# Kernel tuning notes

Hardware: AMD Instinct MI355X
Metric: run time of the kernel (lower is better)

The kernel has to match this reference:

```python
import jax
import jax.numpy as jnp
from jax import lax

D_MODEL = 1024
BATCH = 4
SEQ = 8192
DEPTH = 2

GRID_W = 64
CTX_LEN = 256
N_GROUPS = 4
GROUP_W = D_MODEL // N_GROUPS
MIX_W = N_GROUPS * GROUP_W

GLA_HEADS = 4
GLA_DK = GROUP_W // (2 * GLA_HEADS)
GLA_DV = GROUP_W // GLA_HEADS
GLA_RANK = 16
GLA_GATE_NORMALIZER = 16.0
GLA_LOG_DECAY_MIN = -1.0
GLA_CHUNK = 64

POOL_WINDOWS = (2, 4, 8, 16)
POOL_CH = GROUP_W // len(POOL_WINDOWS)

SGU_CHUNK = 128
SGU_HEADS = 4
SGU_HD = GROUP_W // SGU_HEADS

CONV_WIDTH = 31
FFN_HIDDEN = 2816
FFN_CONV = 3

GLA_QK = GLA_HEADS * GLA_DK
COLS_A = 2 * GLA_QK + 2 * GROUP_W + 2 * GLA_RANK
COLS_B = GROUP_W
COLS_C = 2 * GROUP_W
COLS_D = 2 * GROUP_W
IN_COLS = COLS_A + COLS_B + COLS_C + COLS_D
MIX_SPLITS = (COLS_A, COLS_A + COLS_B, COLS_A + COLS_B + COLS_C)
GLA_SPLITS = (GLA_QK, 2 * GLA_QK, 2 * GLA_QK + GROUP_W, 2 * GLA_QK + 2 * GROUP_W,
              2 * GLA_QK + 2 * GROUP_W + GLA_RANK)

ALPHA = (2 * DEPTH) ** 0.25
BETA = (8 * DEPTH) ** -0.25
EPS = 1e-6


def _norm(x):
    x32 = x.astype(jnp.float32)
    mu = jnp.mean(x32, axis=-1, keepdims=True)
    var = jnp.mean(jnp.square(x32 - mu), axis=-1, keepdims=True)
    return ((x32 - mu) * lax.rsqrt(var + EPS)).astype(x.dtype)


def layer_norm(x, w, b):
    return _norm(x) * w + b


def modulate(x, shift, scale):
    return _norm(x) * (1 + scale) + shift


def split_heads(t, h):
    b, l, _ = t.shape
    return t.reshape(b, l, h, -1).transpose(0, 2, 1, 3)


def merge_heads(t):
    b, h, l, d = t.shape
    return t.transpose(0, 2, 1, 3).reshape(b, l, h * d)


def _to_chunks(t):
    b, h, l, d = t.shape
    return t.reshape(b, h, l // GLA_CHUNK, GLA_CHUNK, d)


def gla_chunk_summaries(k, v, g):
    cum = jnp.cumsum(g, axis=3)
    cum_last = cum[:, :, :, -1, :]
    k_dec = k * jnp.exp(cum_last[:, :, :, None, :] - cum)
    kv = jnp.einsum('bhncd,bhnce->bhnde', k_dec, v)
    return cum, kv, jnp.exp(cum_last)


def gla_chunk_states(kv, decay, s0):
    def step(s, inp):
        kv_n, dec_n = inp
        return dec_n[..., None] * s + kv_n, s
    s_fin, s_start = lax.scan(step, s0, (jnp.moveaxis(kv, 2, 0), jnp.moveaxis(decay, 2, 0)))
    return jnp.moveaxis(s_start, 0, 2), s_fin


def gla_scan(q, k, v, g, s0):
    b, h, l, dv = v.shape
    q, k, v, g = (_to_chunks(t) for t in (q, k, v, g))
    cum, kv, decay = gla_chunk_summaries(k, v, g)
    s_start, s_fin = gla_chunk_states(kv, decay, s0)
    q_in = q * jnp.exp(cum)
    k_in = k * jnp.exp(-cum)
    tri = jnp.tril(jnp.ones((GLA_CHUNK, GLA_CHUNK), dtype=bool))
    a = jnp.where(tri, jnp.einsum('bhncd,bhnsd->bhncs', q_in, k_in), 0.0)
    o = jnp.einsum('bhncs,bhnse->bhnce', a, v) + jnp.einsum('bhncd,bhnde->bhnce', q_in, s_start)
    return o.reshape(b, h, l, dv), s_fin


def gla_final_state(k, v, g, s0):
    _, kv, decay = gla_chunk_summaries(_to_chunks(k), _to_chunks(v), _to_chunks(g))
    _, s_fin = gla_chunk_states(kv, decay, s0)
    return s_fin


def gla_log_decay(z_low, w_up, b_up):
    logit = z_low @ w_up + b_up
    return jnp.maximum(jax.nn.log_sigmoid(logit) / GLA_GATE_NORMALIZER, GLA_LOG_DECAY_MIN)


def gla_mixer(za_lat, za_ctx, w_gate, b_gate, norm_w, with_ctx_out):
    def prep(za):
        q, k, v, r, low_f, low_b = jnp.split(za.astype(jnp.float32), GLA_SPLITS, axis=-1)
        q = split_heads(q, GLA_HEADS) * GLA_DK ** -0.5
        k = split_heads(k, GLA_HEADS)
        v = split_heads(v, GLA_HEADS)
        g_f = split_heads(gla_log_decay(low_f, w_gate[0], b_gate[0]), GLA_HEADS)
        g_b = split_heads(gla_log_decay(low_b, w_gate[1], b_gate[1]), GLA_HEADS)
        return q, k, v, r, g_f, g_b

    def readout(o, r, dtype):
        o = o * lax.rsqrt(jnp.mean(jnp.square(o), axis=-1, keepdims=True) + EPS)
        return (merge_heads(o) * norm_w * jax.nn.silu(r)).astype(dtype)

    flip = lambda t: jnp.flip(t, axis=2)
    s0 = jnp.zeros((za_ctx.shape[0], GLA_HEADS, GLA_DK, GLA_DV), jnp.float32)
    qc, kc, vc, rc, gfc, gbc = prep(za_ctx)
    if with_ctx_out:
        oc_f, s_f = gla_scan(qc, kc, vc, gfc, s0)
        oc_b, s_b = gla_scan(flip(qc), flip(kc), flip(vc), flip(gbc), s0)
        y_ctx = readout(oc_f + flip(oc_b), rc, za_ctx.dtype)
    else:
        s_f = gla_final_state(kc, vc, gfc, s0)
        s_b = gla_final_state(flip(kc), flip(vc), flip(gbc), s0)
        y_ctx = None
    q, k, v, r, g_f, g_b = prep(za_lat)
    o_f, _ = gla_scan(q, k, v, g_f, s_f)
    o_b, _ = gla_scan(flip(q), flip(k), flip(v), flip(g_b), s_b)
    return readout(o_f + flip(o_b), r, za_lat.dtype), y_ctx


def pool_mixer(zb, pool_w, pool_scale):
    b, l, _ = zb.shape
    x32 = zb.astype(jnp.float32)
    cs = jnp.concatenate([jnp.zeros((b, 1, GROUP_W), jnp.float32), jnp.cumsum(x32, axis=1)], axis=1)
    t = jnp.arange(l)
    outs = []
    for gi, w in enumerate(POOL_WINDOWS):
        lo = jnp.clip(t - w // 2, 0, l)
        hi = jnp.clip(t + w - w // 2, 0, l)
        sl = slice(gi * POOL_CH, (gi + 1) * POOL_CH)
        mean = (cs[:, hi, sl] - cs[:, lo, sl]) / (hi - lo).astype(jnp.float32)[None, :, None]
        outs.append(mean - x32[:, :, sl])
    y = jnp.stack(outs, axis=2).astype(zb.dtype)
    y = jnp.einsum('blgc,gcd->blgd', y, pool_w).reshape(b, l, GROUP_W)
    return y * pool_scale


def sgu_mixer(zc, sgu_w, sgu_b, ln_w, ln_b):
    z = jax.nn.gelu(zc)
    u, v = jnp.split(z, 2, axis=-1)
    v = layer_norm(v, ln_w, ln_b)
    b, l, _ = v.shape
    vh = v.reshape(b, l // SGU_CHUNK, SGU_CHUNK, SGU_HEADS, SGU_HD)
    s = jnp.einsum('hts,bnshd->bnthd', sgu_w, vh) + sgu_b.T[:, :, None]
    return u * s.reshape(b, l, GROUP_W)


def conv_module(zd, conv_w, conv_b, ln_w, ln_b):
    a, g = jnp.split(zd, 2, axis=-1)
    y = a * jax.nn.sigmoid(g)
    y = lax.conv_general_dilated(y, conv_w[:, None, :], window_strides=(1,),
                                 padding=[(CONV_WIDTH // 2, CONV_WIDTH // 2)],
                                 dimension_numbers=('NWC', 'WIO', 'NWC'),
                                 feature_group_count=GROUP_W) + conv_b
    return jax.nn.silu(layer_norm(y, ln_w, ln_b))


def conv_ffn(h, w_up, conv_w, w_down, rows, width):
    b, l, _ = h.shape
    u = (h @ w_up).reshape(b, rows, width, 2 * FFN_HIDDEN)
    u = lax.conv_general_dilated(u, conv_w[:, :, None, :], window_strides=(1, 1), padding='SAME',
                                 dimension_numbers=('NHWC', 'HWIO', 'NHWC'),
                                 feature_group_count=2 * FFN_HIDDEN)
    a, g = jnp.split(u.reshape(b, l, 2 * FFN_HIDDEN), 2, axis=-1)
    return (jax.nn.silu(g) * a) @ w_down


def token_mixer(h_lat, h_ctx, w_in, gla_w_gate, gla_b_gate, gla_norm_w, pool_w, pool_scale,
                sgu_w, sgu_b, sgu_ln_w, sgu_ln_b, cm_conv_w, cm_conv_b, cm_ln_w, cm_ln_b, w_out,
                with_ctx_out):
    def other_groups(z):
        _, zb, zc, zd = jnp.split(z, MIX_SPLITS, axis=-1)
        return [pool_mixer(zb, pool_w, pool_scale),
                sgu_mixer(zc, sgu_w, sgu_b, sgu_ln_w, sgu_ln_b),
                conv_module(zd, cm_conv_w, cm_conv_b, cm_ln_w, cm_ln_b)]
    z_lat = h_lat @ w_in
    z_ctx = h_ctx @ (w_in if with_ctx_out else w_in[:, :COLS_A])
    ya_lat, ya_ctx = gla_mixer(z_lat[..., :COLS_A], z_ctx[..., :COLS_A],
                               gla_w_gate, gla_b_gate, gla_norm_w, with_ctx_out)
    y_lat = jnp.concatenate([ya_lat] + other_groups(z_lat), axis=-1) @ w_out
    y_ctx = (jnp.concatenate([ya_ctx] + other_groups(z_ctx), axis=-1) @ w_out) if with_ctx_out else None
    return y_lat, y_ctx


def setup_inputs(seed: int = 0) -> dict:
    key = jax.random.key(seed)
    ks = jax.random.split(key, 26)

    def nrm(k, shape, scale):
        return jax.random.normal(k, shape, jnp.float32) * scale

    return {
        'x': nrm(ks[0], (BATCH, SEQ, D_MODEL), 1.0),
        'c': nrm(ks[1], (BATCH, D_MODEL), 1.0),
        'ctx': nrm(ks[2], (BATCH, CTX_LEN, D_MODEL), 1.0),
        'c_ctx': nrm(ks[3], (D_MODEL,), 1.0),
        'w_mod': nrm(ks[4], (DEPTH, D_MODEL, 6 * D_MODEL), 0.5 * D_MODEL ** -0.5),
        'b_mod': nrm(ks[5], (DEPTH, 6 * D_MODEL), 0.02),
        'w_in': nrm(ks[6], (DEPTH, D_MODEL, IN_COLS), D_MODEL ** -0.5),
        'gla_w_gate': nrm(ks[7], (DEPTH, 2, GLA_RANK, GLA_QK), GLA_RANK ** -0.5),
        'gla_b_gate': nrm(ks[8], (DEPTH, 2, GLA_QK), 0.02),
        'gla_norm_w': 1.0 + nrm(ks[9], (DEPTH, GROUP_W), 0.02),
        'pool_w': nrm(ks[10], (DEPTH, len(POOL_WINDOWS), POOL_CH, POOL_CH), POOL_CH ** -0.5),
        'pool_scale': 1.0 + nrm(ks[11], (DEPTH, GROUP_W), 0.02),
        'sgu_w': nrm(ks[12], (DEPTH, SGU_HEADS, SGU_CHUNK, SGU_CHUNK), SGU_CHUNK ** -0.5),
        'sgu_b': 1.0 + nrm(ks[13], (DEPTH, SGU_HEADS, SGU_CHUNK), 0.02),
        'sgu_ln_w': 1.0 + nrm(ks[14], (DEPTH, GROUP_W), 0.02),
        'sgu_ln_b': nrm(ks[15], (DEPTH, GROUP_W), 0.02),
        'cm_conv_w': nrm(ks[16], (DEPTH, CONV_WIDTH, GROUP_W), CONV_WIDTH ** -0.5),
        'cm_conv_b': nrm(ks[17], (DEPTH, GROUP_W), 0.02),
        'cm_ln_w': 1.0 + nrm(ks[18], (DEPTH, GROUP_W), 0.02),
        'cm_ln_b': nrm(ks[19], (DEPTH, GROUP_W), 0.02),
        'w_out': nrm(ks[20], (DEPTH, MIX_W, D_MODEL), BETA * MIX_W ** -0.5),
        'ffn_w_up': nrm(ks[21], (DEPTH, D_MODEL, 2 * FFN_HIDDEN), D_MODEL ** -0.5),
        'ffn_conv_w': nrm(ks[22], (DEPTH, FFN_CONV, FFN_CONV, 2 * FFN_HIDDEN), 1.0 / FFN_CONV),
        'ffn_w_down': nrm(ks[23], (DEPTH, FFN_HIDDEN, D_MODEL), BETA * FFN_HIDDEN ** -0.5),
        'post_ln_w': 1.0 + nrm(ks[24], (DEPTH, 2, D_MODEL), 0.02),
        'post_ln_b': nrm(ks[25], (DEPTH, 2, D_MODEL), 0.02),
    }


def reference(x, c, ctx, c_ctx, w_mod, b_mod, w_in, gla_w_gate, gla_b_gate, gla_norm_w,
              pool_w, pool_scale, sgu_w, sgu_b, sgu_ln_w, sgu_ln_b, cm_conv_w, cm_conv_b,
              cm_ln_w, cm_ln_b, w_out, ffn_w_up, ffn_conv_w, ffn_w_down, post_ln_w, post_ln_b):
    rows = x.shape[1] // GRID_W
    ctx_len = ctx.shape[1]
    sc = jax.nn.silu(c)
    sc_ctx = jax.nn.silu(c_ctx)
# ... rest of the reference not shown
```

## Files before the change

kernel.hip:

```cpp
#include <hip/hip_runtime.h>
#include <hip/hip_cooperative_groups.h>
#include <cstdio>
#include <cstdint>
namespace cg = cooperative_groups;

#ifndef PROBE_REP
#define PROBE_REP 0
#define PROBE_PH -1
#define PROBE_PH2 -1
#endif
#ifndef MK_COOP
#define MK_COOP 1
#endif

#define DEVI __device__ __forceinline__
#define LAS __attribute__((address_space(3)))
typedef unsigned short bf16_t;
typedef short bf16x8 __attribute__((ext_vector_type(8)));
typedef float f32x4 __attribute__((ext_vector_type(4)));
typedef float f32x2 __attribute__((ext_vector_type(2)));
typedef unsigned u32x4 __attribute__((ext_vector_type(4)));
typedef unsigned u32x2 __attribute__((ext_vector_type(2)));

constexpr int DM = 1024, SEQ = 8192, CTXL = 256, NLAT = 32768, NCTX = 1024, ROWS = 33792;
// ... 202 lines not shown
        cur = nxt; cA = nA; cB = nB; ++ui;
    }
    PG8_WAIT_V(0);
    if (wr == 0) PG8_BAR;
    PG8_BAR;
#undef PG8_SA
#undef PG8_SB
#undef PG8_STAGE
#undef PG8_LDA
#undef PG8_LDB
#undef PG8_MMA
#undef PG8_WAIT_V
#undef PG8_WAIT_L
#undef PG8_BAR
#undef PG8_SCHED
}
}

DEVI void transpose_tile(int wave, float* tile, const float* src, int ld_src, int k0, int n0s, int nvalid, bf16_t* dst, int ld_dst, int n0d, int k0d) {
    const int tid = my_tid_w(wave);
    { const int nn = tid & 63; const int col = n0s + nn; const bool ok = col < nvalid; const int colc = ok ? col : 0;
        float v[8];
#pragma unroll
        for (int i = 0; i < 8; ++i) v[i] = src[(size_t)(k0 + i * 8 + (tid >> 6)) * ld_src + colc];
#pragma unroll
        for (int i = 0; i < 8; ++i) tile[(i * 8 + (tid >> 6)) * 65 + nn] = ok ? v[i] : 0.f; }
    __syncthreads();
#pragma unroll
    for (int i = 0; i < 8; ++i) { const int nn = i * 8 + (tid >> 6), kk = tid & 63; dst[(size_t)(n0d + nn) * ld_dst + k0d + kk] = f2bf(tile[kk * 65 + nn]); }
    __syncthreads();
}

DEVI void mods_item(float* lf, const Params& p, int item) {
    const int tid = my_tid_w(p.wave); const int l = item / 96, cgp = item % 96;
    float* s = lf;
    float* red = lf + 5120;
    for (int i = tid; i < 5120; i += 512) { const int r = i >> 10, k = i & 1023; const float v = (r < 4) ? p.c[r * 1024 + k] : p.c_ctx[k]; s[i] = siluf_(v); }
    __syncthreads();
    const int cc = tid & 63, kg = tid >> 6; const int col = cgp * 64 + cc;
    const float* W = p.w_mod + (size_t)l * 1024 * 6144 + col;
    float a0 = 0.f, a1 = 0.f, a2 = 0.f, a3 = 0.f, a4 = 0.f;
#pragma unroll 8
    for (int k = kg * 128; k < kg * 128 + 128; ++k) { const float w = W[(size_t)k * 6144];
        a0 += s[k] * w; a1 += s[1024 + k] * w; a2 += s[2048 + k] * w; a3 += s[3072 + k] * w; a4 += s[4096 + k] * w; }
    red[(kg * 5 + 0) * 64 + cc] = a0; red[(kg * 5 + 1) * 64 + cc] = a1; red[(kg * 5 + 2) * 64 + cc] = a2; red[(kg * 5 + 3) * 64 + cc] = a3; red[(kg * 5 + 4) * 64 + cc] = a4;
    __syncthreads();
    if (tid < 320) { const int r = tid >> 6, c2 = tid & 63; float sum = p.b_mod[l * 6144 + cgp * 64 + c2];
#pragma unroll
        for (int q = 0; q < 8; ++q) sum += red[(q * 5 + r) * 64 + c2];
        ((float*)(p.ws + OFF_MODS))[(l * 5 + r) * 6144 + cgp * 64 + c2] = sum; }
    __syncthreads();
}

__constant__ int c_cu0[5] = {0, 5, 10, 14, 18};
__constant__ int c_cnu[5] = {5, 5, 4, 4, 4};

DEVI void prep_phase(unsigned char* lds, const Params& p) {
    float* lf = (float*)lds;
    const int T_IN = 16 * 36, T_OUT = 256, T_UP = 16 * 88, T_DN = 44 * 16, T_L = T_IN + T_OUT + T_UP + T_DN;
    const int N_MODS = 192, N_TR = 2 * T_L, N_SGU = 32, N_POOL = 8;
    const int total = N_MODS + N_TR + N_SGU + N_POOL;
    for (int item = blockIdx.x; item < total; item += gridDim.x) {
        if (item < N_MODS) { mods_item(lf, p, item); continue; }
        int it = item - N_MODS;
        if (it < N_TR) {
            const int l = it / T_L; int r = it % T_L;
            if (r < T_IN) { const int kt = r / 36, ntl = r % 36;
                transpose_tile(p.wave, lf, p.w_in + (size_t)l * 1024 * 2080, 2080, kt * 64, ntl * 64, 2080, (bf16_t*)(p.ws + OFF_WIN) + (size_t)l * 2304 * 1024, 1024, ntl * 64, kt * 64); continue; }
            r -= T_IN;
            if (r < T_OUT) { const int kt = r / 16, ntl = r % 16;
                transpose_tile(p.wave, lf, p.w_out + (size_t)l * 1024 * 1024, 1024, kt * 64, ntl * 64, 1024, (bf16_t*)(p.ws + OFF_WOUT) + (size_t)l * 1024 * 1024, 1024, ntl * 64, kt * 64); continue; }
            r -= T_OUT;
            if (r < T_UP) { const int kt = r / 88, ntl = r % 88; const int n0d = ntl * 64; const int unit = n0d >> 8, sgn = (n0d >> 7) & 1, j0 = n0d & 127;
                transpose_tile(p.wave, lf, p.ffn_w_up + (size_t)l * 1024 * 5632, 5632, kt * 64, sgn * FH + unit * 128 + j0, 5632, (bf16_t*)(p.ws + OFF_WUP) + (size_t)l * 5632 * 1024, 1024, n0d, kt * 64); continue; }
            r -= T_UP;
            { const int kt = r / 16, ntl = r % 16;
                transpose_tile(p.wave, lf, p.ffn_w_down + (size_t)l * FH * 1024, 1024, kt * 64, ntl * 64, 1024, (bf16_t*)(p.ws + OFF_WDN) + (size_t)l * 1024 * FH, FH, ntl * 64, kt * 64); continue; }
        }
        it -= N_TR;
        if (it < N_SGU) { bf16_t* d = (bf16_t*)(p.ws + OFF_SGUW); const int base = it * 4096;
            const int t0 = my_tid_w(p.wave); float v[8];
#pragma unroll
            for (int i = 0; i < 8; ++i) v[i] = p.sgu_w[base + i * 512 + t0];
#pragma unroll
            for (int i = 0; i < 8; ++i) d[base + i * 512 + t0] = f2bf(v[i]);
            continue; }
        it -= N_SGU;
        { transpose_tile(p.wave, lf, p.pool_w + (size_t)it * 4096, 64, 0, 0, 64, (bf16_t*)(p.ws + OFF_POOLW) + (size_t)it * 4096, 64, 0, 0); }
    }
}

DEVI void ln_phase(int wave, const float* srcL, const float* srcC, int nrows, const float* lnw, const float* lnb, float* dstX, float* dstOut, const float* mods, int soff, bf16_t* H) {
    const int lane = my_lane(); int wid = wave; asm volatile("" : "+s"(wid));
    const int rstep = gridDim.x * 8;
    int r = blockIdx.x * 8 + wid;
    f32x4 vn[4];
    if (r < nrows) { const float* src = r < NLAT ? srcL + (size_t)r * DM : srcC + (size_t)(r - NLAT) * DM;
#pragma unroll
        for (int i = 0; i < 4; ++i) vn[i] = *(const f32x4*)(src + i * 256 + lane * 4); }
    for (; r < nrows; r += rstep) {
        f32x4 v[4];
#pragma unroll
        for (int i = 0; i < 4; ++i) v[i] = vn[i];
        { const int rn = r + rstep; if (rn < nrows) { const float* src = rn < NLAT ? srcL + (size_t)rn * DM : srcC + (size_t)(rn - NLAT) * DM;
#pragma unroll
            for (int i = 0; i < 4; ++i) vn[i] = *(const f32x4*)(src + i * 256 + lane * 4); } }
        float s = 0.f;
#pragma unroll
// ... 65 lines not shown
        unsigned rv[32];
#pragma unroll
        for (int i = 0; i < 32; ++i) rv[i] = *(const unsigned*)(zs + (t0 + i) * 256 + ch);
#pragma unroll
        for (int tt = 0; tt < 16; ++tt) { const int T = tl.T0 + t0 + tt; const int lo = max(T - hw, 0), hi = min(T + hw, tl.L);
            float s0 = 0.f, s1 = 0.f;
#pragma unroll
            for (int q = 0; q < 16; ++q) { const bool in = (q >= 8 - hw) && (q < 8 + hw); s0 += in ? bflo(rv[tt + q]) : 0.f; s1 += in ? bfhi(rv[tt + q]) : 0.f; }
            const float inv = __builtin_amdgcn_rcpf((float)(hi - lo)); const unsigned xv = rv[tt + 8];
            *(unsigned*)(ys + (t0 + tt) * 264 + ch) = cvt_pk_bf16(s0 * inv - bflo(xv), s1 * inv - bfhi(xv)); } }
    __syncthreads();
    { const int g = pg;
#pragma unroll
        for (int mi = 0; mi < 2; ++mi) { const int mt = (wid & 1) * 2 + mi; const int t = mt * 16 + fr;
            const bf16x8 a0 = *(const bf16x8*)(ys + t * 264 + g * 64 + fq * 8), a1 = *(const bf16x8*)(ys + t * 264 + g * 64 + 32 + fq * 8);
#pragma unroll
            for (int nt = 0; nt < 4; ++nt) {
                f32x4 acc = (f32x4){0.f, 0.f, 0.f, 0.f}; acc = MFMA16(bw[nt][0], a0, acc); acc = MFMA16(bw[nt][1], a1, acc);
                const int col = g * 64 + nt * 16 + 4 * fq; acc *= psc[nt];
                u32x2 w; w.x = cvt_pk_bf16(acc[0], acc[1]); w.y = cvt_pk_bf16(acc[2], acc[3]);
                *(u32x2*)(ycat + (size_t)(tl.row0 + t) * DM + 256 + col) = w; } } }
    __syncthreads();
}

DEVI void sgu_item(unsigned char* lds, const Params& p, int l, const Tile tl) {
    const int tid = my_tid_w(p.wave), wid = tid >> 6, lane = tid & 63, fr = lane & 15, fq = lane >> 4;
    bf16_t* vT = (bf16_t*)lds;
    const bf16_t* z = (const bf16_t*)(p.ws + OFF_Z);
    bf16_t* ycat = (bf16_t*)(p.ws + OFF_H);
    const int h = wid >> 1; const bf16_t* W = (const bf16_t*)(p.ws + OFF_SGUW) + (size_t)(l * 4 + h) * 16384;
    bf16x8 af[4][4]; float bias[4];
#pragma unroll
    for (int mi = 0; mi < 4; ++mi) { const int t = ((wid & 1) * 4 + mi) * 16 + fr; bias[mi] = p.sgu_b[(l * 4 + h) * 128 + t];
#pragma unroll
        for (int ks = 0; ks < 4; ++ks) af[mi][ks] = *(const bf16x8*)(W + t * 128 + ks * 32 + fq * 8); }
    { const f32x4 lw = *(const f32x4*)(p.sgu_ln_w + l * 256 + lane * 4), lb = *(const f32x4*)(p.sgu_ln_b + l * 256 + lane * 4);
#pragma unroll 1
        for (int hb = 0; hb < 2; ++hb) {
        u32x2 vraw[8];
#pragma unroll
        for (int i = 0; i < 8; ++i) vraw[i] = *(const u32x2*)(z + (size_t)(tl.row0 + wid * 16 + hb * 8 + i) * ZP + ZCV + lane * 4);
        f32x4 vo[8];
#pragma unroll
        for (int i = 0; i < 8; ++i) { const u32x2 raw = vraw[i];
            f32x4 v; v[0] = geluf_(bflo(raw.x)); v[1] = geluf_(bfhi(raw.x)); v[2] = geluf_(bflo(raw.y)); v[3] = geluf_(bfhi(raw.y));
            const float mean = wsum(v[0] + v[1] + v[2] + v[3], lane) * (1.0f / 256.0f); v -= mean;
            const float rstd = rsqrtf(wsum(v[0] * v[0] + v[1] * v[1] + v[2] * v[2] + v[3] * v[3], lane) * (1.0f / 256.0f) + EPS);
            vo[i] = v * rstd * lw + lb; }
#pragma unroll
        for (int j = 0; j < 4; ++j) { u32x4 w; w.x = cvt_pk_bf16(vo[0][j], vo[1][j]); w.y = cvt_pk_bf16(vo[2][j], vo[3][j]); w.z = cvt_pk_bf16(vo[4][j], vo[5][j]); w.w = cvt_pk_bf16(vo[6][j], vo[7][j]);
            *(u32x4*)(vT + (lane * 4 + j) * 136 + wid * 16 + hb * 8) = w; } } }
    __syncthreads();
    {
#pragma unroll
        for (int mi = 0; mi < 4; ++mi) { const int mt = (wid & 1) * 4 + mi; const int t = mt * 16 + fr;
            u32x2 uraw[4];
#pragma unroll
            for (int nt = 0; nt < 4; ++nt) uraw[nt] = *(const u32x2*)(z + (size_t)(tl.row0 + t) * ZP + ZCU + h * 64 + nt * 16 + 4 * fq);
#pragma unroll
            for (int nt = 0; nt < 4; ++nt) { f32x4 acc = (f32x4){0.f, 0.f, 0.f, 0.f};
#pragma unroll
                for (int ks = 0; ks < 4; ++ks) { const bf16x8 b = *(const bf16x8*)(vT + (h * 64 + nt * 16 + fr) * 136 + ks * 32 + fq * 8); acc = MFMA16(b, af[mi][ks], acc); }
                const int col = h * 64 + nt * 16 + 4 * fq; const u32x2 raw = uraw[nt]; const float bs = bias[mi];
                const float o0 = geluf_(bflo(raw.x)) * (acc[0] + bs), o1 = geluf_(bfhi(raw.x)) * (acc[1] + bs), o2 = geluf_(bflo(raw.y)) * (acc[2] + bs), o3 = geluf_(bfhi(raw.y)) * (acc[3] + bs);
                u32x2 w; w.x = cvt_pk_bf16(o0, o1); w.y = cvt_pk_bf16(o2, o3);
                *(u32x2*)(ycat + (size_t)(tl.row0 + t) * DM + 512 + col) = w; } } }
    __syncthreads();
}

DEVI void cm_item(unsigned char* lds, const Params& p, int l, const Tile tl) {
    const int tid = my_tid_w(p.wave), wid = tid >> 6, lane = tid & 63;
    float* yg = (float*)lds;
    const bf16_t* z = (const bf16_t*)(p.ws + OFF_Z);
    bf16_t* ycat = (bf16_t*)(p.ws + OFF_H);
    const int c = tid & 255, th = tid >> 8;
    float w[31];
#pragma unroll
    for (int j = 0; j < 31; ++j) w[j] = p.cm_conv_w[(l * 31 + j) * 256 + c];
    const float cb = p.cm_conv_b[l * 256 + c];
    const f32x4 lw = *(const f32x4*)(p.cm_ln_w + l * 256 + lane * 4), lb = *(const f32x4*)(p.cm_ln_b + l * 256 + lane * 4);
    { u32x2 av[12], gv[12];
#pragma unroll
        for (int k = 0; k < 12; ++k) { const int i = tid + k * 512; const int r = min(i >> 6, 93), c4 = (i & 63) * 4; const int T = tl.T0 - 15 + r; const bool ok = T >= 0 && T < tl.L;
            const bf16_t* zp = z + (size_t)(ok ? tl.row0 - 15 + r : tl.row0) * ZP; av[k] = *(const u32x2*)(zp + ZDA + c4); gv[k] = *(const u32x2*)(zp + ZDG + c4); }
#pragma unroll
        for (int k = 0; k < 12; ++k) { const int i = tid + k * 512; const int r = i >> 6, c4 = (i & 63) * 4; const int T = tl.T0 - 15 + r; const bool ok = T >= 0 && T < tl.L;
            if (i < 94 * 64) { f32x4 o = (f32x4){0.f, 0.f, 0.f, 0.f};
                if (ok) { const u32x2 a = av[k], g = gv[k];
                    o[0] = bflo(a.x) * sigmoidf_(bflo(g.x)); o[1] = bfhi(a.x) * sigmoidf_(bfhi(g.x)); o[2] = bflo(a.y) * sigmoidf_(bflo(g.y)); o[3] = bfhi(a.y) * sigmoidf_(bfhi(g.y)); }
                *(f32x4*)(yg + r * 256 + c4) = o; } } }
    __syncthreads();
    float* yo = (float*)(lds + 94 * 256 * 4);
    {
#pragma unroll 1
        for (int bt = 0; bt < 8; ++bt) { float in[34];
#pragma unroll
            for (int i = 0; i < 34; ++i) in[i] = yg[(th * 32 + bt * 4 + i) * 256 + c];
            float s0 = cb, s1 = cb, s2 = cb, s3 = cb;
#pragma unroll
            for (int j = 0; j < 31; ++j) { s0 += in[j] * w[j]; s1 += in[j + 1] * w[j]; s2 += in[j + 2] * w[j]; s3 += in[j + 3] * w[j]; }
            float* op = yo + (th * 32 + bt * 4) * 256 + c; op[0] = s0; op[256] = s1; op[512] = s2; op[768] = s3; } }
    __syncthreads();
    {
#pragma unroll
        for (int i = 0; i < 8; ++i) { const int t = wid * 8 + i; f32x4 v = *(const f32x4*)(yo + t * 256 + lane * 4);
            const float mean = wsum(v[0] + v[1] + v[2] + v[3], lane) * (1.0f / 256.0f); v -= mean;
            const float rstd = rsqrtf(wsum(v[0] * v[0] + v[1] * v[1] + v[2] * v[2] + v[3] * v[3], lane) * (1.0f / 256.0f) + EPS);
            v = v * rstd * lw + lb;
            u32x2 w; w.x = cvt_pk_bf16(siluf_(v[0]), siluf_(v[1])); w.y = cvt_pk_bf16(siluf_(v[2]), siluf_(v[3]));
            *(u32x2*)(ycat + (size_t)(tl.row0 + t) * DM + 768 + lane * 4) = w; } }
    __syncthreads();
}

constexpr int GL_G = 0, GL_WG = 32768, GL_BG = 40960, GL_LOW = 41472, GL_VT = 49664, GL_QIN = 86528, GL_KIN = 103936, GL_STT = 121344, GL_KD = 86528, GL_WG1 = 141824, GL_BG1 = 150016;

DEVI void gla_load_common(int wave, unsigned char* lds, const bf16_t* z, const Tile tl, const float* wgate, const float* bgate) {
// ... 14 lines not shown
        for (int j = 0; j < 8; ++j) asm volatile("" : "+v"(e[tg][j]));
    *(f32x4*)((float*)(lds + GL_WG) + tid * 4) = wg0;
    *(f32x4*)((float*)(lds + GL_WG1) + tid * 4) = wg1;
    if (tid < 128) { ((float*)(lds + GL_BG))[tid] = bg0; ((float*)(lds + GL_BG1))[tid] = bg1; }
    if (tid < 256) { const int t = tid >> 2, part = tid & 3; float* d = low + t * 32 + part * 8;
        d[0] = bflo(lowv.x); d[1] = bfhi(lowv.x); d[2] = bflo(lowv.y); d[3] = bfhi(lowv.y); d[4] = bflo(lowv.z); d[5] = bfhi(lowv.z); d[6] = bflo(lowv.w); d[7] = bfhi(lowv.w); }
#pragma unroll
    for (int tg = 0; tg < 4; ++tg) { u32x4 w; w.x = e[tg][0] | (e[tg][1] << 16); w.y = e[tg][2] | (e[tg][3] << 16); w.z = e[tg][4] | (e[tg][5] << 16); w.w = e[tg][6] | (e[tg][7] << 16);
        *(u32x4*)(vT + ch * 72 + (tb * 4 + tg) * 8) = w; }
}
DEVI void gla_gates(unsigned char* lds, const Params& p, int l, int dir) {
    const int tid = my_tid_w(p.wave);
    float* G = (float*)(lds + GL_G); float* WG = (float*)(lds + (dir ? GL_WG1 : GL_WG)); const float* BG = (const float*)(lds + (dir ? GL_BG1 : GL_BG)); const float* low = (const float*)(lds + GL_LOW);
    __syncthreads();
    { const int t = tid >> 3, cgp = tid & 7; f32x4 lv[4];
#pragma unroll
        for (int r4 = 0; r4 < 4; ++r4) lv[r4] = *(const f32x4*)(low + t * 32 + dir * 16 + r4 * 4);
        f32x4 a[4];
#pragma unroll
        for (int j4 = 0; j4 < 4; ++j4) a[j4] = *(const f32x4*)(BG + cgp * 16 + j4 * 4);
#pragma unroll
        for (int r = 0; r < 16; ++r) { const float lr = lv[r >> 2][r & 3];
#pragma unroll
            for (int j4 = 0; j4 < 4; ++j4) a[j4] += lr * *(const f32x4*)(WG + r * 128 + cgp * 16 + j4 * 4); }
#pragma unroll
        for (int j4 = 0; j4 < 4; ++j4) { f32x4 g;
#pragma unroll
            for (int e = 0; e < 4; ++e) g[e] = fmaxf(logsigf_(a[j4][e]) * (1.0f / 16.0f), -1.0f);
            *(f32x4*)(G + t * 128 + cgp * 16 + j4 * 4) = g; } }
    __syncthreads();
    {
        const int col = tid & 127, seg = tid >> 7; float loc[16]; float run = 0.f;
#pragma unroll
        for (int i = 0; i < 16; ++i) { const int t = dir ? (seg * 16 + 15 - i) : (seg * 16 + i); run += G[t * 128 + col]; loc[i] = run; }
        WG[seg * 128 + col] = run;
        __syncthreads();
        float off = 0.f;
#pragma unroll
        for (int sg = 0; sg < 4; ++sg) { const float v = WG[sg * 128 + col]; off += (dir ? (sg > seg) : (sg < seg)) ? v : 0.f; }
#pragma unroll
        for (int i = 0; i < 16; ++i) { const int t = dir ? (seg * 16 + 15 - i) : (seg * 16 + i); G[t * 128 + col] = loc[i] + off; }
    }
    __syncthreads();
}

DEVI void gla_sum_item(unsigned char* lds, const Params& p, int l, const Tile tl) {
    const int tid = my_tid_w(p.wave), wid = tid >> 6, lane = tid & 63, fr = lane & 15, fq = lane >> 4;
    const bf16_t* z = (const bf16_t*)(p.ws + OFF_Z);
    float* ST = (float*)(p.ws + OFF_ST); float* DEC = (float*)(p.ws + OFF_DEC);
    const float* G = (const float*)(lds + GL_G); bf16_t* KD = (bf16_t*)(lds + GL_KD); const bf16_t* vT = (const bf16_t*)(lds + GL_VT);
    const int cid = tl.row0 >> 6;
    gla_load_common(p.wave, lds, z, tl, p.gla_w_gate + (size_t)l * 4096, p.gla_b_gate + l * 256);
    for (int dir = 0; dir < 2; ++dir) {
        gla_gates(lds, p, l, dir);
        { const int col = tid & 127, tq = tid >> 7; const float cl = G[(dir ? 0 : 63) * 128 + col];
            bf16_t kr[16];
#pragma unroll
            for (int tt = 0; tt < 16; ++tt) kr[tt] = z[(size_t)(tl.row0 + tq * 16 + tt) * ZP + ZK + col];
            float kd[16];
#pragma unroll
            for (int tt = 0; tt < 16; ++tt) kd[tt] = bf2f(kr[tt]) * __expf(cl - G[(tq * 16 + tt) * 128 + col]);
            u32x4 w0, w1;
            w0.x = cvt_pk_bf16(kd[0], kd[1]); w0.y = cvt_pk_bf16(kd[2], kd[3]); w0.z = cvt_pk_bf16(kd[4], kd[5]); w0.w = cvt_pk_bf16(kd[6], kd[7]);
            w1.x = cvt_pk_bf16(kd[8], kd[9]); w1.y = cvt_pk_bf16(kd[10], kd[11]); w1.z = cvt_pk_bf16(kd[12], kd[13]); w1.w = cvt_pk_bf16(kd[14], kd[15]);
            *(u32x4*)(KD + col * 72 + tq * 16) = w0; *(u32x4*)(KD + col * 72 + tq * 16 + 8) = w1;
            if (tid < 128) DEC[((size_t)(cid * 4 + (col >> 5)) * 2 + dir) * 32 + (col & 31)] = __expf(cl); }
        __syncthreads();
        { const int h = wid >> 1, mt = wid & 1;
            const bf16x8 a0 = *(const bf16x8*)(KD + (h * 32 + mt * 16 + fr) * 72 + fq * 8), a1 = *(const bf16x8*)(KD + (h * 32 + mt * 16 + fr) * 72 + 32 + fq * 8);
#pragma unroll
            for (int nt = 0; nt < 4; ++nt) { const bf16x8 b0 = *(const bf16x8*)(vT + (h * 64 + nt * 16 + fr) * 72 + fq * 8), b1 = *(const bf16x8*)(vT + (h * 64 + nt * 16 + fr) * 72 + 32 + fq * 8);
                f32x4 acc = (f32x4){0.f, 0.f, 0.f, 0.f}; acc = MFMA16(b0, a0, acc); acc = MFMA16(b1, a1, acc);
                *(f32x4*)(ST + ((size_t)(cid * 4 + h) * 2 + dir) * 2048 + (mt * 16 + fr) * 64 + nt * 16 + 4 * fq) = acc; } }
        __syncthreads();
    }
}

DEVI void gla_scan_phase(const Params& p) {
    float* ST = (float*)(p.ws + OFF_ST); const float* DEC = (const float*)(p.ws + OFF_DEC);
    for (int gt = blockIdx.x * 512 + my_tid_w(p.wave); gt < 65536; gt += gridDim.x * 512) {
        const int chain = gt >> 11, e = gt & 2047; const int dir = chain & 1, h = (chain >> 1) & 3, b = chain >> 3; const int d = e >> 6;
        float S = 0.f;
        for (int s0 = 0; s0 < 132; s0 += 12) {
            float kv[12], dc[12];
#pragma unroll
            for (int j = 0; j < 12; ++j) { const int s = s0 + j; const int cid = (s < 4) ? (512 + b * 4 + (dir ? 3 - s : s)) : (b * 128 + (dir ? 131 - s : s - 4));
                const size_t slot = (size_t)(cid * 4 + h) * 2 + dir; kv[j] = ST[slot * 2048 + e]; dc[j] = DEC[slot * 32 + d]; }
#pragma unroll
            for (int j = 0; j < 12; ++j) { const int s = s0 + j; const int cid = (s < 4) ? (512 + b * 4 + (dir ? 3 - s : s)) : (b * 128 + (dir ? 131 - s : s - 4));
                const size_t slot = (size_t)(cid * 4 + h) * 2 + dir; ST[slot * 2048 + e] = S; S = dc[j] * S + kv[j]; }
        }
    }
}

DEVI void gla_out_item(unsigned char* lds, const Params& p, int l, const Tile tl) {
    const int tid = my_tid_w(p.wave), wid = tid >> 6, lane = tid & 63, fr = lane & 15, fq = lane >> 4;
    const bf16_t* z = (const bf16_t*)(p.ws + OFF_Z);
    bf16_t* ycat = (bf16_t*)(p.ws + OFF_H);
    const float* ST = (const float*)(p.ws + OFF_ST);
    const float* G = (const float*)(lds + GL_G); bf16_t* QIN = (bf16_t*)(lds + GL_QIN); bf16_t* KIN = (bf16_t*)(lds + GL_KIN); bf16_t* STT = (bf16_t*)(lds + GL_STT);
    const bf16_t* vT = (const bf16_t*)(lds + GL_VT); bf16_t* AB = (bf16_t*)(lds + GL_G) + wid * 2304;
    const int cid = tl.row0 >> 6; const int h = wid >> 1, half = wid & 1;
    gla_load_common(p.wave, lds, z, tl, p.gla_w_gate + (size_t)l * 4096, p.gla_b_gate + l * 256);
    f32x4 o[2][4];
#pragma unroll
    for (int mi = 0; mi < 2; ++mi)
#pragma unroll
        for (int nt = 0; nt < 4; ++nt) o[mi][nt] = (f32x4){0.f, 0.f, 0.f, 0.f};
    for (int dir = 0; dir < 2; ++dir) {
        gla_gates(lds, p, l, dir);
        { const int col = tid & 127, tq = tid >> 7;
#pragma unroll 1
            for (int hb = 0; hb < 2; ++hb) {
                bf16_t qr[8], kr[8]; const bf16_t* zp = z + (size_t)(tl.row0 + tq * 16 + hb * 8) * ZP + col;
#pragma unroll
                for (int tt = 0; tt < 8; ++tt) { qr[tt] = zp[(size_t)tt * ZP + ZQ]; kr[tt] = zp[(size_t)tt * ZP + ZK]; }
#pragma unroll
                for (int tt = 0; tt < 8; ++tt) { const int t = tq * 16 + hb * 8 + tt; const float cum = G[t * 128 + col];
                    const float q = bf2f(qr[tt]) * 0.17677669529663687f * __expf(cum);
                    const float k = bf2f(kr[tt]) * __expf(-cum);
                    QIN[t * 136 + col] = f2bf(q); KIN[t * 136 + col] = f2bf(k); } }
            { const int he = tid & 255, dq = tid >> 8; const float* sp = ST + ((size_t)(cid * 4 + (he >> 6)) * 2 + dir) * 2048 + (dq * 16) * 64 + (he & 63);
                float sv[16];
#pragma unroll
                for (int j = 0; j < 16; ++j) sv[j] = sp[j * 64];
                u32x4 w0, w1;
                w0.x = cvt_pk_bf16(sv[0], sv[1]); w0.y = cvt_pk_bf16(sv[2], sv[3]); w0.z = cvt_pk_bf16(sv[4], sv[5]); w0.w = cvt_pk_bf16(sv[6], sv[7]);
                w1.x = cvt_pk_bf16(sv[8], sv[9]); w1.y = cvt_pk_bf16(sv[10], sv[11]); w1.z = cvt_pk_bf16(sv[12], sv[13]); w1.w = cvt_pk_bf16(sv[14], sv[15]);
                *(u32x4*)(STT + he * 40 + dq * 16) = w0; *(u32x4*)(STT + he * 40 + dq * 16 + 8) = w1; } }
        __syncthreads();
#pragma unroll
        for (int mi = 0; mi < 2; ++mi) { const int t = (half * 2 + mi) * 16 + fr; const bf16x8 qa = *(const bf16x8*)(QIN + t * 136 + h * 32 + fq * 8);
#pragma unroll
            for (int st = 0; st < 4; ++st) { const bf16x8 kb = *(const bf16x8*)(KIN + (st * 16 + fr) * 136 + h * 32 + fq * 8);
                f32x4 acc = (f32x4){0.f, 0.f, 0.f, 0.f}; acc = MFMA16(kb, qa, acc);
                const int s0 = st * 16 + 4 * fq;
#pragma unroll
                for (int j = 0; j < 4; ++j) { const int s = s0 + j; const bool keep = dir ? (s >= t) : (s <= t); acc[j] = keep ? acc[j] : 0.f; }
                u32x2 w; w.x = cvt_pk_bf16(acc[0], acc[1]); w.y = cvt_pk_bf16(acc[2], acc[3]);
                *(u32x2*)(AB + (mi * 16 + fr) * 72 + s0) = w; } }
        __syncthreads();
#pragma unroll
        for (int mi = 0; mi < 2; ++mi) { const int t = (half * 2 + mi) * 16 + fr;
            const bf16x8 aa0 = *(const bf16x8*)(AB + (mi * 16 + fr) * 72 + fq * 8), aa1 = *(const bf16x8*)(AB + (mi * 16 + fr) * 72 + 32 + fq * 8);
            const bf16x8 qa = *(const bf16x8*)(QIN + t * 136 + h * 32 + fq * 8);
#pragma unroll
            for (int nt = 0; nt < 4; ++nt) { const int er = h * 64 + nt * 16 + fr;
                const bf16x8 vb0 = *(const bf16x8*)(vT + er * 72 + fq * 8), vb1 = *(const bf16x8*)(vT + er * 72 + 32 + fq * 8), sb = *(const bf16x8*)(STT + er * 40 + fq * 8);
                o[mi][nt] = MFMA16(vb0, aa0, o[mi][nt]); o[mi][nt] = MFMA16(vb1, aa1, o[mi][nt]); o[mi][nt] = MFMA16(sb, qa, o[mi][nt]); } }
        __syncthreads();
    }
#pragma unroll
    for (int mi = 0; mi < 2; ++mi) { const int t = (half * 2 + mi) * 16 + fr; float ss = 0.f;
#pragma unroll
        for (int nt = 0; nt < 4; ++nt) ss += o[mi][nt][0] * o[mi][nt][0] + o[mi][nt][1] * o[mi][nt][1] + o[mi][nt][2] * o[mi][nt][2] + o[mi][nt][3] * o[mi][nt][3];
        ss += shx(ss, 16, lane); ss += shx(ss, 32, lane);
        const float rs = rsqrtf(ss * (1.0f / 64.0f) + EPS);
#pragma unroll
        for (int nt = 0; nt < 4; ++nt) { const int col = h * 64 + nt * 16 + 4 * fq; const f32x4 nw = *(const f32x4*)(p.gla_norm_w + l * 256 + col);
            const u32x2 raw = *(const u32x2*)(z + (size_t)(tl.row0 + t) * ZP + ZR + col);
            const float v0 = o[mi][nt][0] * rs * nw[0] * siluf_(bflo(raw.x)), v1 = o[mi][nt][1] * rs * nw[1] * siluf_(bfhi(raw.x)), v2 = o[mi][nt][2] * rs * nw[2] * siluf_(bflo(raw.y)), v3 = o[mi][nt][3] * rs * nw[3] * siluf_(bfhi(raw.y));
            u32x2 w; w.x = cvt_pk_bf16(v0, v1); w.y = cvt_pk_bf16(v2, v3);
            *(u32x2*)(ycat + (size_t)(tl.row0 + t) * DM + col) = w; } }
    __syncthreads();
}

DEVI void mix_phase(unsigned char* lds, const Params& p, int l) {
    const int n64 = (l == 0) ? 528 : 512, n128 = (l == 0) ? 264 : 256;
    const int nD = n64, nS = 528, nB = n64, nC = n128;
    const int total = nD + nS + nB + nC;
    for (int item = blockIdx.x; item < total; item += gridDim.x) {
        int it = item;
        if (it < nD) { cm_item(lds, p, l, tile_of(it, 64)); continue; }
        it -= nD;
        if (it < nS) { gla_sum_item(lds, p, l, tile_of(it, 64)); continue; }
        it -= nS;
        if (it < nB) { pool_item(lds, p, l, tile_of(it, 64)); continue; }
        it -= nB;
        sgu_item(lds, p, l, tile_of(it, 128));
    }
}
DEVI void gla_out_phase(unsigned char* lds, const Params& p, int l) {
    const int n64 = (l == 0) ? 528 : 512;
    for (int item = blockIdx.x; item < n64; item += gridDim.x) gla_out_item(lds, p, l, tile_of(item, 64));
}

struct ConvItem { int uu, row0, c0, seqc0, width, gr; bool lat; };
DEVI ConvItem conv_decode(int j, int npx, int xg, int tg) {
    ConvItem it; it.uu = j / npx; const Tile tl = tile_of(xg * npx + (j % npx), 64);
    it.lat = tl.L == SEQ; it.gr = tl.T0 >> 6; it.row0 = tl.row0; it.c0 = tg * 8; it.seqc0 = (it.lat ? 0 : tl.T0) + it.c0; it.width = it.lat ? 64 : CTXL; return it;
}
DEVI void conv_issue(const ConvItem& it, const bf16_t* U, int lane, unsigned (&va)[3][10], unsigned (&vg)[3][10]) {
#pragma unroll
    for (int dr = 0; dr < 3; ++dr) {
        const bool rvalid = it.lat ? (it.gr + dr - 1 >= 0 && it.gr + dr - 1 < 128) : (dr == 1);
        const int rbase = rvalid ? (it.row0 + (it.lat ? (dr - 1) * 64 : 0)) : it.row0;
        const bf16_t* pb = U + ((size_t)(rbase + it.c0) * UPITCH + it.uu * 256 + lane * 2);
#pragma unroll
        for (int q = 0; q < 10; ++q) { const int col = it.seqc0 + q - 1; const bool cvalid = col >= 0 && col < it.width;
            const bf16_t* pq = pb + (cvalid ? (q - 1) : 0) * UPITCH;
            va[dr][q] = *(const unsigned*)pq; vg[dr][q] = *(const unsigned*)(pq + 128); }
    }
}
DEVI void ffnconv_phase(unsigned char* lds, const Params& p, int l, int chunk) {
    const int lane = my_lane(); const int tg = p.wave;
    const int nu = c_cnu[chunk], u0 = c_cu0[chunk]; const int kc = FH;
    const int ntile = (l == 0) ? 528 : 512, npx = ntile >> 3;
    const bf16_t* U = (const bf16_t*)(p.ws + OFF_U); bf16_t* ACT = (bf16_t*)(p.ws + OFF_ACT);
    const int xg = blockIdx.x & 7, slot = blockIdx.x >> 3, nslot = gridDim.x >> 3, jend = nu * npx;
    float wA[9][2], wG[9][2];
#pragma unroll
    for (int t = 0; t < 9; ++t) { wA[t][0] = 0.f; wA[t][1] = 0.f; wG[t][0] = 0.f; wG[t][1] = 0.f; }
    int cur_uu = -1;
    unsigned va[3][10], vg[3][10], na[3][10], ng[3][10];
    int j = slot;
    if (j < jend) { const ConvItem it = conv_decode(j, npx, xg, tg); conv_issue(it, U, lane, va, vg); }
    for (; j < jend; j += nslot) {
        const ConvItem it = conv_decode(j, npx, xg, tg);
        const int jn = j + nslot;
        if (jn < jend) { const ConvItem nx = conv_decode(jn, npx, xg, tg); conv_issue(nx, U, lane, na, ng); }
        if (it.uu != cur_uu) {
#pragma unroll
            for (int t = 0; t < 9; ++t) { const float* wp = p.ffn_conv_w + ((size_t)l * 9 + t) * 5632 + (u0 + it.uu) * 128 + lane * 2;
                const f32x2 a = *(const f32x2*)wp, g = *(const f32x2*)(wp + FH); wA[t][0] = a[0]; wA[t][1] = a[1]; wG[t][0] = g[0]; wG[t][1] = g[1]; }
            cur_uu = it.uu;
        }
        float aA[8][2], aG[8][2];
#pragma unroll
        for (int t = 0; t < 8; ++t) { aA[t][0] = 0.f; aA[t][1] = 0.f; aG[t][0] = 0.f; aG[t][1] = 0.f; }
#pragma unroll
        for (int dr = 0; dr < 3; ++dr) {
            const bool rvalid = it.lat ? (it.gr + dr - 1 >= 0 && it.gr + dr - 1 < 128) : (dr == 1);
#pragma unroll
            for (int q = 0; q < 10; ++q) { const int col = it.seqc0 + q - 1; const bool ok = rvalid && col >= 0 && col < it.width;
                va[dr][q] = ok ? va[dr][q] : 0u; vg[dr][q] = ok ? vg[dr][q] : 0u; }
#pragma unroll
            for (int t = 0; t < 8; ++t)
#pragma unroll
                for (int dc = 0; dc < 3; ++dc) { const int tap = dr * 3 + dc; const unsigned a = va[dr][t + dc], g = vg[dr][t + dc];
                    aA[t][0] += bflo(a) * wA[tap][0]; aA[t][1] += bfhi(a) * wA[tap][1]; aG[t][0] += bflo(g) * wG[tap][0]; aG[t][1] += bfhi(g) * wG[tap][1]; }
        }
        bf16_t* ap = ACT + (size_t)(it.row0 + it.c0) * kc + (u0 + it.uu) * 128 + lane * 2;
#pragma unroll
        for (int t = 0; t < 8; ++t) *(unsigned*)(ap + (size_t)t * kc) = cvt_pk_bf16(siluf_(aG[t][0]) * aA[t][0], siluf_(aG[t][1]) * aA[t][1]);
#pragma unroll
        for (int dr = 0; dr < 3; ++dr)
#pragma unroll
            for (int q = 0; q < 10; ++q) { va[dr][q] = na[dr][q]; vg[dr][q] = ng[dr][q]; }
    }
}

#define XB_TMO      128
#define XB_XCNT(j)  (256  + 64 * (j))
#define XB_XSUB(j)  (1280 + 64 * (j))
#define XB_XGEN(j)  (2304 + 64 * (j))
#define XB_TOP      3328
#define XB_TOPGEN   3392
#define XB_SPIN_CAP (1u << 22)
DEVI unsigned xb_ld(unsigned* p) { return __hip_atomic_load(p, __ATOMIC_RELAXED, __HIP_MEMORY_SCOPE_AGENT); }
// ... 21 lines not shown
    nloc = mine > 0u ? mine : 1u; nx = cnt > 0u ? cnt : 1u;
}
DEVI void xcd_barrier(const XcdBarrier& b) {
    asm volatile("s_waitcnt vmcnt(0)" ::: "memory");
    __syncthreads();
    if (threadIdx.x == 0) {
        unsigned* bar = b.bar;
        __builtin_amdgcn_s_waitcnt(0);
        unsigned nloc = b.st[0], nx = b.st[1];
        if (nloc == 0u) { xcd_barrier_complete(bar, b.x, nloc, nx); b.st[0] = nloc; b.st[1] = nx; }
        const unsigned old = xb_add(&bar[XB_XSUB(b.x)], 1u);
        const unsigned gen = old / nloc;
        if (old + 1u == (gen + 1u) * nloc) {
            __builtin_amdgcn_fence(__ATOMIC_RELEASE, "agent");
            asm volatile("s_waitcnt vmcnt(0)" ::: "memory");
            const unsigned og = xb_add(&bar[XB_TOP], 1u);
            const unsigned tg = og / nx;
            if (og + 1u == (tg + 1u) * nx) xb_add(&bar[XB_TOPGEN], 1u);
            else XB_SPIN(xb_ld(&bar[XB_TOPGEN]) == tg, bar);
            __builtin_amdgcn_fence(__ATOMIC_ACQUIRE, "agent");
            xb_add(&bar[XB_XGEN(b.x)], 1u);
            asm volatile("s_waitcnt vmcnt(0)" ::: "memory");
        } else {
            XB_SPIN(xb_ld(&bar[XB_XGEN(b.x)]) == gen, bar);
            __builtin_amdgcn_fence(__ATOMIC_ACQUIRE, "agent");
            asm volatile("s_waitcnt vmcnt(0)" ::: "memory");
        }
    }
    __syncthreads();
}

constexpr int PH_PER_LAYER = 19, N_PHASES = 1 + 2 * PH_PER_LAYER;

DEVI void run_phase(unsigned char* shm, const Params& p, int ph) {
    LAS unsigned char* lds3 = (LAS unsigned char*)shm;
    unsigned char* ws = p.ws;
    const float* mods = (const float*)(ws + OFF_MODS);
    float* X = (float*)(ws + OFF_X); bf16_t* H = (bf16_t*)(ws + OFF_H); bf16_t* Z = (bf16_t*)(ws + OFF_Z); bf16_t* U = (bf16_t*)(ws + OFF_U); bf16_t* ACT = (bf16_t*)(ws + OFF_ACT);
    if (ph == 0) { prep_phase(shm, p); return; }
    const int l = (ph - 1) / PH_PER_LAYER, k = (ph - 1) % PH_PER_LAYER;
    const float* ml = mods + l * 5 * 6144;
    const int Mrows = (l == 0) ? ROWS : NLAT;
    pg8::StaticOrder S;
    switch (k) {
    case 0: if (l == 0) ln_phase(p.wave, p.x, p.ctx, ROWS, nullptr, nullptr, nullptr, nullptr, ml, 0, H); break;
    case 1: { pg8::Gemm g{H, (const bf16_t*)(ws + OFF_WIN) + (size_t)l * 2304 * 1024, ROWS, ZP, 1024}; S.init(g.M, g.N, gridDim.x, blockIdx.x);
        pg8::EpiBf16 E{Z, ZP}; pg8::gemm_phase(lds3, g, S, E, p.wave); } break;
    case 2: mix_phase(shm, p, l); break;
    case 3: gla_scan_phase(p); break;
    case 4: gla_out_phase(shm, p, l); break;
    case 5: { pg8::Gemm g{H, (const bf16_t*)(ws + OFF_WOUT) + (size_t)l * 1024 * 1024, Mrows, 1024, 1024}; S.init(g.M, g.N, gridDim.x, blockIdx.x);
        pg8::EpiRes E{X, l == 0 ? p.x : X, l == 0 ? p.ctx : X + (size_t)NLAT * DM, ml, 2 * 1024, 0}; pg8::gemm_phase(lds3, g, S, E, p.wave); } break;
    case 6: ln_phase(p.wave, X, X + (size_t)NLAT * DM, Mrows, p.post_ln_w + (l * 2 + 0) * 1024, p.post_ln_b + (l * 2 + 0) * 1024, X, nullptr, ml, 3 * 1024, H); break;
    case 7: case 9: case 11: case 13: case 15: { const int ch = (k - 7) >> 1; const int u0 = c_cu0[ch], nu = c_cnu[ch];
        pg8::Gemm g{H, (const bf16_t*)(ws + OFF_WUP) + (size_t)l * 5632 * 1024 + (size_t)u0 * 256 * 1024, Mrows, nu * 256, 1024}; S.init(g.M, g.N, gridDim.x, blockIdx.x);
        pg8::EpiBf16 E{U, UPITCH}; pg8::gemm_phase(lds3, g, S, E, p.wave); } break;
    case 8: case 10: case 12: case 14: case 16: ffnconv_phase(shm, p, l, (k - 8) >> 1); break;
    case 17: { pg8::Gemm g{ACT, (const bf16_t*)(ws + OFF_WDN) + (size_t)l * 1024 * FH, Mrows, 1024, FH}; S.init(g.M, g.N, gridDim.x, blockIdx.x);
        pg8::EpiRes E{X, X, X + (size_t)NLAT * DM, ml, 5 * 1024, 0}; pg8::gemm_phase(lds3, g, S, E, p.wave); } break;
    case 18:
        if (l == 0) ln_phase(p.wave, X, X + (size_t)NLAT * DM, ROWS, p.post_ln_w + (l * 2 + 1) * 1024, p.post_ln_b + (l * 2 + 1) * 1024, X, nullptr, mods + 5 * 6144, 0, H);
        else ln_phase(p.wave, X, X + (size_t)NLAT * DM, NLAT, p.post_ln_w + (l * 2 + 1) * 1024, p.post_ln_b + (l * 2 + 1) * 1024, nullptr, p.out, nullptr, 0, nullptr);
        break;
    }
}

__global__ void __launch_bounds__(512, 2) mega(Params p, int ph_lo, int ph_hi, int coop) {
    extern __shared__ __attribute__((aligned(16))) unsigned char shm[];
    unsigned* bar = (unsigned*)(p.ws + OFF_CTL);
    volatile LAS unsigned* st = (volatile LAS unsigned*)((LAS unsigned char*)shm + (LDS_BYTES - 16));
    if (threadIdx.x == 0) { st[0] = 0u; st[1] = 0u; }
    __syncthreads();
    const XcdBarrier xb = xcd_barrier_post(bar, st);
    Params q = p; q.wave = __builtin_amdgcn_readfirstlane((int)(threadIdx.x >> 6));
    for (int ph = ph_lo; ph < ph_hi; ++ph) {
        if (ph == 1 + PH_PER_LAYER) continue;
        run_phase(shm, q, ph);
#if PROBE_REP > 0
        if (ph == PROBE_PH || ph == PROBE_PH2) for (int rep = 0; rep < PROBE_REP; ++rep) { xcd_barrier(xb); run_phase(shm, q, ph); }
#endif
        if (coop && ph + 1 < ph_hi) {
            if (ph == 0) cg::this_grid().sync();
            else xcd_barrier(xb);
        }
    }
}

extern "C" void kernel_launch(void* const* d_in, const int* in_sizes, int n_in, void* d_out, int out_size, void* d_ws, size_t ws_size, hipStream_t stream) {
    static int grid = 0;
    if (grid == 0) {
        if (n_in != 26 || ws_size < WS_END) { fprintf(stderr, "kernel_launch: unexpected n_in %d / ws_size %zu (need %zu)\n", n_in, ws_size, (size_t)WS_END); grid = -1; return; }
        int dev = 0, cus = 0, per_cu = 0;
        hipGetDevice(&dev); hipDeviceGetAttribute(&cus, hipDeviceAttributeMultiprocessorCount, dev);
        if (hipFuncSetAttribute((const void*)mega, hipFuncAttributeMaxDynamicSharedMemorySize, LDS_BYTES) != hipSuccess) { fprintf(stderr, "kernel_launch: hipFuncSetAttribute failed\n"); grid = -1; return; }
        if (hipOccupancyMaxActiveBlocksPerMultiprocessor(&per_cu, (const void*)mega, 512, LDS_BYTES) != hipSuccess || per_cu < 1) { fprintf(stderr, "kernel_launch: occupancy query says %d\n", per_cu); per_cu = 1; }
        (void)hipGetLastError();
        grid = cus * 1;
    }
    if (grid < 0) return;
    Params p{};
    const float** pp = (const float**)&p;
    for (int i = 0; i < 26; ++i) pp[i] = (const float*)d_in[i];
    p.wave = 0; p.pad_ = 0;
    p.out = (float*)d_out; p.ws = (unsigned char*)d_ws;
#if MK_COOP
    hipMemsetAsync((char*)d_ws + OFF_CTL, 0, 16384, stream);
    int lo = 0, hi = N_PHASES, coop = 1;
    void* args[] = {&p, &lo, &hi, &coop};
    hipError_t e = hipLaunchCooperativeKernel((const void*)mega, dim3(grid), dim3(512), args, LDS_BYTES, stream);
    if (e != hipSuccess) fprintf(stderr, "cooperative launch failed: %s (grid %d)\n", hipGetErrorString(e), grid);
#else
    for (int ph = 0; ph < N_PHASES; ++ph) {
        if (ph == 1 + PH_PER_LAYER) continue;
        hipLaunchKernelGGL(mega, dim3(grid), dim3(512), LDS_BYTES, stream, p, ph, ph + 1, 0);
    }
#endif
}
```

Before: 3.136 ms.

## Hoist global loads ahead of gate computation and rebalance layer-0 FFN chunks

```diff
diff --git a/kernel.hip b/kernel.hip
--- a/kernel.hip
+++ b/kernel.hip
@@ -278,8 +278,8 @@
     __syncthreads();
 }
 
-__constant__ int c_cu0[5] = {0, 5, 10, 14, 18};
-__constant__ int c_cnu[5] = {5, 5, 4, 4, 4};
+__constant__ int c_cu0[2][5] = {{0, 5, 10, 15, 20}, {0, 5, 10, 14, 18}};
+__constant__ int c_cnu[2][5] = {{5, 5, 5, 5, 2}, {5, 5, 4, 4, 4}};
 
 DEVI void prep_phase(unsigned char* lds, const Params& p) {
     float* lf = (float*)lds;
@@ -451,16 +451,18 @@
             *(u32x4*)(vT + (lane * 4 + j) * 136 + wid * 16 + hb * 8) = w; } } }
     __syncthreads();
     {
+        u32x2 uraw4[4][4];
+#pragma unroll
+        for (int mi = 0; mi < 4; ++mi)
+#pragma unroll
+            for (int nt = 0; nt < 4; ++nt) uraw4[mi][nt] = *(const u32x2*)(z + (size_t)(tl.row0 + ((wid & 1) * 4 + mi) * 16 + fr) * ZP + ZCU + h * 64 + nt * 16 + 4 * fq);
 #pragma unroll
         for (int mi = 0; mi < 4; ++mi) { const int mt = (wid & 1) * 4 + mi; const int t = mt * 16 + fr;
-            u32x2 uraw[4];
-#pragma unroll
-            for (int nt = 0; nt < 4; ++nt) uraw[nt] = *(const u32x2*)(z + (size_t)(tl.row0 + t) * ZP + ZCU + h * 64 + nt * 16 + 4 * fq);
 #pragma unroll
             for (int nt = 0; nt < 4; ++nt) { f32x4 acc = (f32x4){0.f, 0.f, 0.f, 0.f};
 #pragma unroll
                 for (int ks = 0; ks < 4; ++ks) { const bf16x8 b = *(const bf16x8*)(vT + (h * 64 + nt * 16 + fr) * 136 + ks * 32 + fq * 8); acc = MFMA16(b, af[mi][ks], acc); }
-                const int col = h * 64 + nt * 16 + 4 * fq; const u32x2 raw = uraw[nt]; const float bs = bias[mi];
+                const int col = h * 64 + nt * 16 + 4 * fq; const u32x2 raw = uraw4[mi][nt]; const float bs = bias[mi];
                 const float o0 = geluf_(bflo(raw.x)) * (acc[0] + bs), o1 = geluf_(bfhi(raw.x)) * (acc[1] + bs), o2 = geluf_(bflo(raw.y)) * (acc[2] + bs), o3 = geluf_(bfhi(raw.y)) * (acc[3] + bs);
                 u32x2 w; w.x = cvt_pk_bf16(o0, o1); w.y = cvt_pk_bf16(o2, o3);
                 *(u32x2*)(ycat + (size_t)(tl.row0 + t) * DM + 512 + col) = w; } } }
@@ -581,11 +583,12 @@
     const int cid = tl.row0 >> 6;
     gla_load_common(p.wave, lds, z, tl, p.gla_w_gate + (size_t)l * 4096, p.gla_b_gate + l * 256);
     for (int dir = 0; dir < 2; ++dir) {
+        unsigned kr[16];
+        { const int col = tid & 127, tq = tid >> 7;
+#pragma unroll
+            for (int tt = 0; tt < 16; ++tt) kr[tt] = z[(size_t)(tl.row0 + tq * 16 + tt) * ZP + ZK + col]; }
         gla_gates(lds, p, l, dir);
         { const int col = tid & 127, tq = tid >> 7; const float cl = G[(dir ? 0 : 63) * 128 + col];
-            bf16_t kr[16];
-#pragma unroll
-            for (int tt = 0; tt < 16; ++tt) kr[tt] = z[(size_t)(tl.row0 + tq * 16 + tt) * ZP + ZK + col];
             float kd[16];
 #pragma unroll
             for (int tt = 0; tt < 16; ++tt) kd[tt] = bf2f(kr[tt]) * __expf(cl - G[(tq * 16 + tt) * 128 + col]);
@@ -637,22 +640,22 @@
 #pragma unroll
         for (int nt = 0; nt < 4; ++nt) o[mi][nt] = (f32x4){0.f, 0.f, 0.f, 0.f};
     for (int dir = 0; dir < 2; ++dir) {
+        unsigned qr[8], kr[8]; float sv[16];
+        { const int cp = tid & 63, tq8 = tid >> 6; const bf16_t* zp = z + (size_t)(tl.row0 + tq8 * 8) * ZP + 2 * cp;
+#pragma unroll
+            for (int tt = 0; tt < 8; ++tt) { qr[tt] = *(const unsigned*)(zp + (size_t)tt * ZP + ZQ); kr[tt] = *(const unsigned*)(zp + (size_t)tt * ZP + ZK); }
+        }
         gla_gates(lds, p, l, dir);
-        { const int col = tid & 127, tq = tid >> 7;
-#pragma unroll 1
-            for (int hb = 0; hb < 2; ++hb) {
-                bf16_t qr[8], kr[8]; const bf16_t* zp = z + (size_t)(tl.row0 + tq * 16 + hb * 8) * ZP + col;
-#pragma unroll
-                for (int tt = 0; tt < 8; ++tt) { qr[tt] = zp[(size_t)tt * ZP + ZQ]; kr[tt] = zp[(size_t)tt * ZP + ZK]; }
-#pragma unroll
-                for (int tt = 0; tt < 8; ++tt) { const int t = tq * 16 + hb * 8 + tt; const float cum = G[t * 128 + col];
-                    const float q = bf2f(qr[tt]) * 0.17677669529663687f * __expf(cum);
-                    const float k = bf2f(kr[tt]) * __expf(-cum);
-                    QIN[t * 136 + col] = f2bf(q); KIN[t * 136 + col] = f2bf(k); } }
+        { const int cp = tid & 63, tq8 = tid >> 6;
             { const int he = tid & 255, dq = tid >> 8; const float* sp = ST + ((size_t)(cid * 4 + (he >> 6)) * 2 + dir) * 2048 + (dq * 16) * 64 + (he & 63);
-                float sv[16];
-#pragma unroll
-                for (int j = 0; j < 16; ++j) sv[j] = sp[j * 64];
+#pragma unroll
+                for (int j = 0; j < 16; ++j) sv[j] = sp[j * 64]; }
+#pragma unroll
+            for (int tt = 0; tt < 8; ++tt) { const int t = tq8 * 8 + tt; const f32x2 cum = *(const f32x2*)(G + t * 128 + 2 * cp);
+                const float e0 = __expf(cum[0]), e1 = __expf(cum[1]);
+                *(unsigned*)(QIN + t * 136 + 2 * cp) = cvt_pk_bf16(bflo(qr[tt]) * 0.17677669529663687f * e0, bfhi(qr[tt]) * 0.17677669529663687f * e1);
+                *(unsigned*)(KIN + t * 136 + 2 * cp) = cvt_pk_bf16(bflo(kr[tt]) * __builtin_amdgcn_rcpf(e0), bfhi(kr[tt]) * __builtin_amdgcn_rcpf(e1)); }
+            { const int he = tid & 255, dq = tid >> 8;
                 u32x4 w0, w1;
                 w0.x = cvt_pk_bf16(sv[0], sv[1]); w0.y = cvt_pk_bf16(sv[2], sv[3]); w0.z = cvt_pk_bf16(sv[4], sv[5]); w0.w = cvt_pk_bf16(sv[6], sv[7]);
                 w1.x = cvt_pk_bf16(sv[8], sv[9]); w1.y = cvt_pk_bf16(sv[10], sv[11]); w1.z = cvt_pk_bf16(sv[12], sv[13]); w1.w = cvt_pk_bf16(sv[14], sv[15]);
@@ -733,7 +736,7 @@
 }
 DEVI void ffnconv_phase(unsigned char* lds, const Params& p, int l, int chunk) {
     const int lane = my_lane(); const int tg = p.wave;
-    const int nu = c_cnu[chunk], u0 = c_cu0[chunk]; const int kc = FH;
+    const int nu = c_cnu[l][chunk], u0 = c_cu0[l][chunk]; const int kc = FH;
     const int ntile = (l == 0) ? 528 : 512, npx = ntile >> 3;
     const bf16_t* U = (const bf16_t*)(p.ws + OFF_U); bf16_t* ACT = (bf16_t*)(p.ws + OFF_ACT);
     const int xg = blockIdx.x & 7, slot = blockIdx.x >> 3, nslot = gridDim.x >> 3, jend = nu * npx;
@@ -861,7 +864,7 @@
     case 5: { pg8::Gemm g{H, (const bf16_t*)(ws + OFF_WOUT) + (size_t)l * 1024 * 1024, Mrows, 1024, 1024}; S.init(g.M, g.N, gridDim.x, blockIdx.x);
         pg8::EpiRes E{X, l == 0 ? p.x : X, l == 0 ? p.ctx : X + (size_t)NLAT * DM, ml, 2 * 1024, 0}; pg8::gemm_phase(lds3, g, S, E, p.wave); } break;
     case 6: ln_phase(p.wave, X, X + (size_t)NLAT * DM, Mrows, p.post_ln_w + (l * 2 + 0) * 1024, p.post_ln_b + (l * 2 + 0) * 1024, X, nullptr, ml, 3 * 1024, H); break;
-    case 7: case 9: case 11: case 13: case 15: { const int ch = (k - 7) >> 1; const int u0 = c_cu0[ch], nu = c_cnu[ch];
+    case 7: case 9: case 11: case 13: case 15: { const int ch = (k - 7) >> 1; const int u0 = c_cu0[l][ch], nu = c_cnu[l][ch];
         pg8::Gemm g{H, (const bf16_t*)(ws + OFF_WUP) + (size_t)l * 5632 * 1024 + (size_t)u0 * 256 * 1024, Mrows, nu * 256, 1024}; S.init(g.M, g.N, gridDim.x, blockIdx.x);
         pg8::EpiBf16 E{U, UPITCH}; pg8::gemm_phase(lds3, g, S, E, p.wave); } break;
     case 8: case 10: case 12: case 14: case 16: ffnconv_phase(shm, p, l, (k - 8) >> 1); break;
@@ -889,8 +892,8 @@
         if (ph == PROBE_PH || ph == PROBE_PH2) for (int rep = 0; rep < PROBE_REP; ++rep) { xcd_barrier(xb); run_phase(shm, q, ph); }
 #endif
         if (coop && ph + 1 < ph_hi) {
-            if (ph == 0) cg::this_grid().sync();
-            else xcd_barrier(xb);
+            if (coop == 2) cg::this_grid().sync();
+            xcd_barrier(xb);
         }
     }
 }
```

After: 3.102 ms. Within noise of the previous version (-1.1%).
